# Optimization experiments

Hardware: AMD Instinct MI355X
Metric: run time of the kernel (lower is better)

Reference implementation:

```python
import jax
import jax.numpy as jnp
from jax import lax

D_MODEL = 1024
BATCH = 8
SEQ = 2048
DEPTH = 4
DEC_BATCH = 128
DEC_SEQ = 4

N_MEM = 256
RW_HEADS = 12
RW_HEAD = 64
D_RW = RW_HEADS * RW_HEAD
W_LORA = 64
A_LORA = 64
V_LORA = 32
G_LORA = 128
RW_COLS = 3 * D_RW + W_LORA + A_LORA + G_LORA
GN_EPS = 64e-5
LRU_BLOCKS = 12
LRU_BW = 64
D_LRU = LRU_BLOCKS * LRU_BW
CONV_W = 4
LRU_C = 8.0
XA_HEADS = 4
XA_HEAD = 128
D_XA = XA_HEADS * XA_HEAD
N_BRANCH = 3
D_IN = RW_COLS + 2 * D_LRU + D_XA + N_BRANCH * D_MODEL
IN_SPLITS = (RW_COLS, RW_COLS + D_LRU, RW_COLS + 2 * D_LRU, RW_COLS + 2 * D_LRU + D_XA)
RW_SPLITS = (D_RW, 2 * D_RW, 3 * D_RW, 3 * D_RW + W_LORA, 3 * D_RW + W_LORA + A_LORA)
D_FF = ((-(-8 * D_MODEL // 3) + 255) // 256) * 256
ALPHA = (2 * DEPTH) ** 0.25
BETA = (8 * DEPTH) ** -0.25
LN_EPS = 1e-5


f32 = jnp.float32


def _layer_norm(x, g, b, eps=LN_EPS):
    xf = x.astype(f32)
    mu = jnp.mean(xf, axis=-1, keepdims=True)
    var = jnp.mean(jnp.square(xf - mu), axis=-1, keepdims=True)
    return ((xf - mu) * lax.rsqrt(var + eps) * g.astype(f32) + b.astype(f32)).astype(x.dtype)


def _token_shift(p, prev, mu):
    p_prev = jnp.concatenate([prev[:, None].astype(p.dtype), p[:, :-1]], axis=1)
    return p + (p_prev - p) * mu


def _wkv7_scan(r, decay, k, v, kk, a, s0):
    def step(S, inp):
        r_t, w_t, k_t, v_t, kk_t, a_t = inp
        sa = jnp.einsum('bhvk,bhk->bhv', S, -kk_t)
        S = (S * w_t[:, :, None, :] + sa[..., None] * (kk_t * a_t)[:, :, None, :]
             + v_t[..., None] * k_t[:, :, None, :])
        y = jnp.einsum('bhvk,bhk->bhv', S, r_t)
        return S, y
    xs = tuple(jnp.moveaxis(t.astype(f32), 1, 0) for t in (r, decay, k, v, kk, a))
    S, ys = lax.scan(step, s0.astype(f32), xs)
    return jnp.moveaxis(ys, 0, 1), S


def _rwkv7_branch(l, p_rw, shift_prev, s0, v_first, P):
    B, T, _ = p_rw.shape
    xs = _token_shift(p_rw, shift_prev, P['rw_mu'][l])
    r, k, v, wd, ad, gd = jnp.split(xs, RW_SPLITS, axis=-1)
    w = -jax.nn.softplus(-(P['rw_w0'][l] + jnp.tanh(wd) @ P['rw_w2'][l])) - 0.5
    decay = jnp.exp(-jnp.exp(w.astype(f32)))
    a = jax.nn.sigmoid(P['rw_a0'][l] + ad @ P['rw_a2'][l])
    g = jax.nn.sigmoid(gd) @ P['rw_g2'][l]
    if l == 0:
        v_first = v
    else:
        j = l - 1
        v = v + (v_first - v) * jax.nn.sigmoid(P['rw_v0'][j] + (v @ P['rw_v1'][j]) @ P['rw_v2'][j])
    heads = lambda t: t.reshape(B, T, RW_HEADS, RW_HEAD)
    kk = heads(k * P['rw_kk'][l]).astype(f32)
    kk = kk / jnp.maximum(jnp.sqrt(jnp.sum(kk * kk, axis=-1, keepdims=True)), 1e-12)
    k = k * (1 + (a - 1) * P['rw_ka'][l])
    rh, kh, vh = heads(r), heads(k), heads(v)
    y, s_new = _wkv7_scan(rh, heads(decay), kh, vh, kk, heads(a), s0)
    y = _layer_norm(y.astype(p_rw.dtype), P['rw_gn_g'][l].reshape(RW_HEADS, RW_HEAD),
                    P['rw_gn_b'][l].reshape(RW_HEADS, RW_HEAD), GN_EPS)
    bonus = jnp.sum(rh * kh * P['rw_rk'][l], axis=-1, keepdims=True) * vh
    out = ((y + bonus).reshape(B, T, D_RW) * g) @ P['w_rw_out'][l]
    return out, v_first, s_new.astype(p_rw.dtype)


def _lin_combine(c1, c2):
    a1, u1 = c1
    a2, u2 = c2
    return a1 * a2, a2 * u1 + u2


def _rglru_branch(l, p_lx, p_lg, conv_buf, h0, P):
    B, T, _ = p_lx.shape
    xpad = jnp.concatenate([conv_buf.astype(p_lx.dtype), p_lx], axis=1)
    w = P['lru_conv_w'][l]
    xc = P['lru_conv_b'][l] + w[CONV_W - 1] * p_lx
    for j in range(CONV_W - 1):
        xc = xc + w[j] * xpad[:, j:j + T]
    xh = xc.reshape(B, T, LRU_BLOCKS, LRU_BW)
    rg = jax.nn.sigmoid(jnp.einsum('btni,nij->btnj', xh, P['lru_w_rg'][l])
                        + P['lru_b_rg'][l].reshape(LRU_BLOCKS, LRU_BW))
    ig = jax.nn.sigmoid(jnp.einsum('btni,nij->btnj', xh, P['lru_w_ig'][l])
                        + P['lru_b_ig'][l].reshape(LRU_BLOCKS, LRU_BW))
    log_a = -LRU_C * rg.astype(f32) * jax.nn.softplus(
        -P['lru_lambda'][l].astype(f32)).reshape(LRU_BLOCKS, LRU_BW)
    a = jnp.exp(log_a).reshape(B, T, D_LRU)
    u = (jnp.sqrt(-jnp.expm1(2.0 * log_a)) * (ig * xh).astype(f32)).reshape(B, T, D_LRU)
    a_cum, u_cum = lax.associative_scan(_lin_combine, (a, u), axis=1)
    h = a_cum * h0.astype(f32)[:, None] + u_cum
    out = (h.astype(p_lg.dtype) * jax.nn.gelu(p_lg)) @ P['w_lru_out'][l]
    return out, xpad[:, T:], h[:, -1].astype(p_lx.dtype)


def _memory_branch(l, q, mem_k, mem_v, P):
    B, T, _ = q.shape
    qh = q.reshape(B, T, XA_HEADS, XA_HEAD)
    s = jnp.einsum('bthd,bmhd->bhtm', qh, mem_k.astype(q.dtype)).astype(f32) * (XA_HEAD ** -0.5)
    p = jax.nn.softmax(s, axis=-1).astype(q.dtype)
    o = jnp.einsum('bhtm,bmhd->bthd', p, mem_v.astype(q.dtype)).reshape(B, T, D_XA)
    return o @ P['w_xa_out'][l]


def _layer(l, x, mem_k, mem_v, shift_prev, s0, conv_buf, h0, v_first, P):
    proj = x @ P['w_in'][l]
    p_rw, p_lx, p_lg, q, gates = jnp.split(proj, IN_SPLITS, axis=-1)
    o_rw, v_first, s_new = _rwkv7_branch(l, p_rw, shift_prev, s0, v_first, P)
    o_lru, conv_new, h_new = _rglru_branch(l, p_lx, p_lg, conv_buf, h0, P)
    o_xa = _memory_branch(l, q, mem_k, mem_v, P)
    g_rw, g_lru, g_xa = jnp.split(jax.nn.sigmoid(gates), N_BRANCH, axis=-1)
    mix = (g_rw * o_rw + g_lru * o_lru + g_xa * o_xa) @ P['w_o'][l]
    x = _layer_norm(ALPHA * x + mix, P['ln1_g'][l], P['ln1_b'][l])
    u, gt = jnp.split(x @ P['w_ffn_in'][l], 2, axis=-1)
    ffn = (jax.nn.silu(gt) * u) @ P['w_ffn_out'][l]
    x = _layer_norm(ALPHA * x + ffn, P['ln2_g'][l], P['ln2_b'][l])
    return x, v_first, p_rw[:, -1], s_new, conv_new, h_new


def _trunk(x, mem_k, mem_v, shift, wkv, conv, h, P):
    v_first = None
    n_sh, n_wkv, n_conv, n_h = [], [], [], []
    for l in range(DEPTH):
        x, v_first, s_sh, s_wkv, s_conv, s_h = _layer(
            l, x, mem_k[l], mem_v[l], shift[l], wkv[l], conv[l], h[l], v_first, P)
        n_sh.append(s_sh)
        n_wkv.append(s_wkv)
        n_conv.append(s_conv)
        n_h.append(s_h)
    return x, jnp.stack(n_sh), jnp.stack(n_wkv), jnp.stack(n_conv), jnp.stack(n_h)


def _nrm(k, shape, scale):
    return jax.random.normal(k, shape, f32) * scale


def setup_inputs(seed: int = 0) -> dict:
    key = jax.random.key(seed)
    ks = iter(jax.random.split(key, 48))
    nk = lambda: next(ks)
    u_lam = jax.random.uniform(nk(), (DEPTH, D_LRU), f32, 0.9, 0.999)
    s_lam = u_lam ** (1.0 / LRU_C)
    d = {}
    d['x_prompt'] = _nrm(nk(), (BATCH, SEQ, D_MODEL), 1.0)
    d['x_sample'] = _nrm(nk(), (DEC_BATCH, DEC_SEQ, D_MODEL), 1.0)
    d['mem_prompt'] = _nrm(nk(), (BATCH, N_MEM, D_MODEL), 1.0)
    d['state_rwkv_shift'] = _nrm(nk(), (DEPTH, DEC_BATCH, RW_COLS), 1.0)
    d['state_rwkv_wkv'] = _nrm(nk(), (DEPTH, DEC_BATCH, RW_HEADS, RW_HEAD, RW_HEAD), 0.3)
    d['state_lru_conv'] = _nrm(nk(), (DEPTH, DEC_BATCH, CONV_W - 1, D_LRU), 1.0)
    d['state_lru_h'] = _nrm(nk(), (DEPTH, DEC_BATCH, D_LRU), 0.5)
    d['cache_mem_k'] = _nrm(nk(), (DEPTH, DEC_BATCH, N_MEM, XA_HEADS, XA_HEAD), 1.0)
    d['cache_mem_v'] = _nrm(nk(), (DEPTH, DEC_BATCH, N_MEM, XA_HEADS, XA_HEAD), 1.0)
    d['w_in'] = _nrm(nk(), (DEPTH, D_MODEL, D_IN), D_MODEL ** -0.5)
    d['rw_mu'] = jax.random.uniform(nk(), (DEPTH, RW_COLS), f32, 0.0, 1.0)
    d['rw_w0'] = jax.random.uniform(nk(), (DEPTH, D_RW), f32, -4.0, 1.0)
    d['rw_w2'] = _nrm(nk(), (DEPTH, W_LORA, D_RW), 0.5 * W_LORA ** -0.5)
    d['rw_a0'] = _nrm(nk(), (DEPTH, D_RW), 0.5)
    d['rw_a2'] = _nrm(nk(), (DEPTH, A_LORA, D_RW), A_LORA ** -0.5)
    d['rw_g2'] = _nrm(nk(), (DEPTH, G_LORA, D_RW), G_LORA ** -0.5)
    d['rw_v0'] = _nrm(nk(), (DEPTH - 1, D_RW), 0.5)
    d['rw_v1'] = _nrm(nk(), (DEPTH - 1, D_RW, V_LORA), D_RW ** -0.5)
    d['rw_v2'] = _nrm(nk(), (DEPTH - 1, V_LORA, D_RW), V_LORA ** -0.5)
    d['rw_kk'] = 0.85 + _nrm(nk(), (DEPTH, D_RW), 0.05)
    d['rw_ka'] = 1.0 + _nrm(nk(), (DEPTH, D_RW), 0.05)
    d['rw_rk'] = _nrm(nk(), (DEPTH, RW_HEADS, RW_HEAD), 0.1)
    d['rw_gn_g'] = 1.0 + _nrm(nk(), (DEPTH, D_RW), 0.02)
    d['rw_gn_b'] = _nrm(nk(), (DEPTH, D_RW), 0.02)
    d['w_rw_out'] = _nrm(nk(), (DEPTH, D_RW, D_MODEL), D_RW ** -0.5)
    d['lru_conv_w'] = _nrm(nk(), (DEPTH, CONV_W, D_LRU), CONV_W ** -0.5)
    d['lru_conv_b'] = _nrm(nk(), (DEPTH, D_LRU), 0.02)
    d['lru_w_rg'] = _nrm(nk(), (DEPTH, LRU_BLOCKS, LRU_BW, LRU_BW), LRU_BW ** -0.5)
    d['lru_b_rg'] = _nrm(nk(), (DEPTH, D_LRU), 0.1)
    d['lru_w_ig'] = _nrm(nk(), (DEPTH, LRU_BLOCKS, LRU_BW, LRU_BW), LRU_BW ** -0.5)
    d['lru_b_ig'] = _nrm(nk(), (DEPTH, D_LRU), 0.1)
    d['lru_lambda'] = jnp.log(s_lam) - jnp.log1p(-s_lam)
    d['w_lru_out'] = _nrm(nk(), (DEPTH, D_LRU, D_MODEL), D_LRU ** -0.5)
    d['w_mem_kv'] = _nrm(nk(), (DEPTH, D_MODEL, 2 * D_XA), D_MODEL ** -0.5)
    d['w_xa_out'] = _nrm(nk(), (DEPTH, D_XA, D_MODEL), D_XA ** -0.5)
    d['w_o'] = _nrm(nk(), (DEPTH, D_MODEL, D_MODEL), BETA * D_MODEL ** -0.5)
    d['ln1_g'] = 1.0 + _nrm(nk(), (DEPTH, D_MODEL), 0.02)
    d['ln1_b'] = _nrm(nk(), (DEPTH, D_MODEL), 0.02)
    d['w_ffn_in'] = _nrm(nk(), (DEPTH, D_MODEL, 2 * D_FF), D_MODEL ** -0.5)
    d['w_ffn_out'] = _nrm(nk(), (DEPTH, D_FF, D_MODEL), BETA * D_FF ** -0.5)
# ... rest of the reference not shown
```

## Files before the change

kernel.hip:

```cpp
#include <hip/hip_runtime.h>
#include <hip/hip_cooperative_groups.h>
#include <cstdio>
#include <type_traits>
namespace cg = cooperative_groups;

typedef unsigned short bf16_t;
typedef __attribute__((ext_vector_type(8))) short bf16x8;
typedef __attribute__((ext_vector_type(4))) float f32x4;

constexpr int D = 1024, MP = 16384, MS = 512, MT = 16896, NL = 4;
constexpr int DIN = 7680, DRW = 768, DLRU = 768, DXA = 512, DFF = 2816, RWC = 2560;
constexpr int C_LX = 2560, C_LG = 3328, C_Q = 4096, C_G = 4608;
constexpr int NSEQ = 136;
constexpr float ALPHA = 1.681792830507429f;

constexpr size_t O_Y = 0;
constexpr size_t O_SHP = O_Y + (size_t)MT * D;
constexpr size_t O_WKVP = O_SHP + (size_t)NL * 8 * RWC;
constexpr size_t O_CONVP = O_WKVP + (size_t)NL * 8 * 12 * 64 * 64;
constexpr size_t O_HP = O_CONVP + (size_t)NL * 8 * 3 * DLRU;
constexpr size_t O_MKP = O_HP + (size_t)NL * 8 * DLRU;
constexpr size_t O_MVP = O_MKP + (size_t)NL * 8 * 256 * 512;
constexpr size_t O_SHS = O_MVP + (size_t)NL * 8 * 256 * 512;
constexpr size_t O_WKVS = O_SHS + (size_t)NL * 128 * RWC;
// ... 217 lines not shown
                                          int K, int m0, int n0, char* lds, f32x4 (&acc)[MTW][NTW]) {
  constexpr int SB = GEMM_STAGE_BYTES(MTW, NTW), NLD = GEMM_NLD(MTW, NTW);
  static_assert(NLD == 4 || NLD == 3, "vmcnt immediates below assume 3 or 4 loads per k-step");
  const int TX = tid_();
  const int lane = TX & 63, wv = TX >> 6;
  const int wr = wv >> 1, wc = wv & 1, fr = lane & 15, fq = lane >> 4;
  const int obs = lane * 16;
  const int ob = obs ^ (((obs >> 9) & 1) << 5);
  const int srow = wv * 16 + (ob >> 6), scol = (ob & 63) >> 1;
  const bf16_t* ga = A + (size_t)(m0 + srow) * lda + scol;
  const bf16_t* gb0 = Bt + (size_t)(n0 + gemm_brow<NTW>(wv, ob >> 6)) * ldb + scol;
  const bf16_t* gb1 = Bt + (size_t)(n0 + gemm_brow<NTW>(wv + 4, ob >> 6)) * ldb + scol;
  char* wbase = lds + wv * 1024;
  const int fo = swz(fr, fq * 16);
  const unsigned lbase = (unsigned)(unsigned long)((__attribute__((address_space(3))) char*)lds);
  const unsigned a_off = lbase + (wr * MTW) * 1024 + fo, b_off = lbase + MTW * 2048 + (wc * NTW) * 1024 + fo;
  const int nk = K >> 5;
  for (int kt = 0; kt < nk; ++kt) {
    if (kt + 2 < nk) { if (NLD == 4) asm volatile("s_waitcnt vmcnt(8)" ::: "memory"); else asm volatile("s_waitcnt vmcnt(6)" ::: "memory"); }
    else if (kt + 1 < nk) { if (NLD == 4) asm volatile("s_waitcnt vmcnt(4)" ::: "memory"); else asm volatile("s_waitcnt vmcnt(3)" ::: "memory"); }
    else asm volatile("s_waitcnt vmcnt(0)" ::: "memory");
    __builtin_amdgcn_s_barrier();
    asm volatile("" ::: "memory");
    static_assert(MTW == 4, "fragment read block below is written for 4 m-tiles per wave");
    const unsigned sa_ = a_off + (kt & 3) * SB, sb_ = b_off + (kt & 3) * SB;
    bf16x8 af[MTW], bfr[NTW];
    af[0] = lds_rd128<0>(sa_); af[1] = lds_rd128<1024>(sa_); af[2] = lds_rd128<2048>(sa_); af[3] = lds_rd128<3072>(sa_);
    bfr[0] = lds_rd128<0>(sb_); bfr[1] = lds_rd128<1024>(sb_);
    if constexpr (NTW == 4) { bfr[2] = lds_rd128<2048>(sb_); bfr[3] = lds_rd128<3072>(sb_); }
    if (kt + 3 < nk) gemm_issue<MTW, NTW>(ga, lda, gb0, gb1, kt + 3, wbase + ((kt + 3) & 3) * SB);
    if constexpr (NTW == 4)
      asm volatile("s_waitcnt lgkmcnt(0)" : "+v"(af[0]), "+v"(af[1]), "+v"(af[2]), "+v"(af[3]), "+v"(bfr[0]), "+v"(bfr[1]), "+v"(bfr[2]), "+v"(bfr[3]) :: "memory");
    else
      asm volatile("s_waitcnt lgkmcnt(0)" : "+v"(af[0]), "+v"(af[1]), "+v"(af[2]), "+v"(af[3]), "+v"(bfr[0]), "+v"(bfr[1]) :: "memory");
#pragma unroll
    for (int mt = 0; mt < MTW; ++mt)
#pragma unroll
      for (int nt = 0; nt < NTW; ++nt) acc[mt][nt] = MFMA(bfr[nt], af[mt], acc[mt][nt]);
  }
  asm volatile("s_waitcnt lgkmcnt(0)" ::: "memory");
  __builtin_amdgcn_s_barrier();
  asm volatile("" ::: "memory");
}

template <int MTW, int NTW>
__device__ __forceinline__ void gemm_main(const bf16_t* __restrict__ A, int lda, const bf16_t* __restrict__ Bt, int ldb,
                                          int K, int m0, int n0, char* lds, f32x4 (&acc)[MTW][NTW]) {
  gemm_prologue<MTW, NTW>(A, lda, Bt, ldb, m0, n0, lds);
  gemm_loop<MTW, NTW>(A, lda, Bt, ldb, K, m0, n0, lds, acc);
}

__device__ __forceinline__ uint4 pack8(const f32x4& a, const f32x4& b) {
  uint4 o;
  o.x = (unsigned)f2bf(a[0]) | ((unsigned)f2bf(a[1]) << 16);
  o.y = (unsigned)f2bf(a[2]) | ((unsigned)f2bf(a[3]) << 16);
  o.z = (unsigned)f2bf(b[0]) | ((unsigned)f2bf(b[1]) << 16);
  o.w = (unsigned)f2bf(b[2]) | ((unsigned)f2bf(b[3]) << 16);
  return o;
}

struct TileIter {
  int L, Lend, step;
};
__device__ __forceinline__ TileIter tile_iter(int ntiles) {
  const int G = (int)gridDim.x, b = (int)blockIdx.x;
  TileIter it;
  if ((G & 7) == 0) {
    const int tpx = (ntiles + 7) >> 3, x = b & 7;
    it.L = x * tpx + (b >> 3);
    it.Lend = min(ntiles, (x + 1) * tpx);
    it.step = G >> 3;
  } else {
    it.L = b; it.Lend = ntiles; it.step = G;
  }
  return it;
}
__device__ __forceinline__ void tile_mn(int L, int nM, int nN, int& m, int& n) {
  const int full = (nM >> 3) * 8 * nN;
  if (L < full) {
    const int band = L / (8 * nN), r = L % (8 * nN);
    n = r >> 3; m = band * 8 + (r & 7);
  } else {
    const int rem = nM & 7, r = L - full;
    n = r / rem; m = (nM >> 3) * 8 + r % rem;
  }
}

template <int MTW, int NTW>
__device__ __forceinline__ void zero_acc(f32x4 (&acc)[MTW][NTW]) {
#pragma unroll
  for (int a = 0; a < MTW; ++a)
#pragma unroll
    for (int b = 0; b < NTW; ++b) acc[a][b] = f32x4{0.f, 0.f, 0.f, 0.f};
}

__device__ void transpose_tile(const float* __restrict__ W, int ldw, bf16_t* __restrict__ Wt, int ldt, int k0, int n0,
                               int perm, char* lds) {
  const int TX = tid_();
  float* tile = (float*)lds;
  const int tid = TX;
  const int c = tid & 63, r0 = tid >> 6;
#pragma unroll
  for (int r = 0; r < 16; ++r) {
    int row = r * 4 + r0;
    tile[row * 65 + c] = W[(size_t)(k0 + row) * ldw + n0 + c];
  }
  __syncthreads();
#pragma unroll
  for (int r = 0; r < 16; ++r) {
    int n = n0 + r * 4 + r0;
    int np = n;
    if (perm) {
      if (n < DFF) np = (n >> 3) * 16 + (n & 7);
      else { int j = n - DFF; np = (j >> 3) * 16 + 8 + (j & 7); }
    }
    Wt[(size_t)np * ldt + k0 + c] = f2bf(tile[c * 65 + (r * 4 + r0)]);
  }
  __syncthreads();
}

__device__ __forceinline__ void convert_job(const float* __restrict__ src, bf16_t* __restrict__ dst, int K, int N, int nmat,
                                            int perm, int& start, char* lds) {
  const int tk = K / 64, tn = N / 64;
  const int ntiles = nmat * tk * tn;
  const int G = (int)gridDim.x;
  const int first = (((int)blockIdx.x - start) % G + G) % G;
  for (int i = first; i < ntiles; i += G) {
    const int mat = i / (tk * tn), r = i % (tk * tn);
    const int kt = r / tn, nt = r % tn;
    transpose_tile(src + (size_t)mat * K * N, N, dst + (size_t)mat * K * N, K, kt * 64, nt * 64, perm, lds);
  }
  start += ntiles;
}

__device__ void phase_convert(const Params& p, char* lds) {
  const int TX = tid_();
  char* ws = p.ws;
  int start = 0;
  convert_job(p.in[I_WIN], (bf16_t*)(ws + W_IN), 1024, 7680, NL, 0, start, lds);
  convert_job(p.in[I_WFFNIN], (bf16_t*)(ws + W_FFNIN), 1024, 5632, NL, 1, start, lds);
  convert_job(p.in[I_WFFNOUT], (bf16_t*)(ws + W_FFNOUT), 2816, 1024, NL, 0, start, lds);
  convert_job(p.in[I_WRWOUT], (bf16_t*)(ws + W_RWOUT), 768, 1024, NL, 0, start, lds);
  convert_job(p.in[I_WLRUOUT], (bf16_t*)(ws + W_LRUOUT), 768, 1024, NL, 0, start, lds);
  convert_job(p.in[I_WXAOUT], (bf16_t*)(ws + W_XAOUT), 512, 1024, NL, 0, start, lds);
  convert_job(p.in[I_WO], (bf16_t*)(ws + W_O), 1024, 1024, NL, 0, start, lds);
  convert_job(p.in[I_WMEMKV], (bf16_t*)(ws + W_MEMKV), 1024, 1024, NL, 0, start, lds);
  convert_job(p.in[I_W2], (bf16_t*)(ws + W_W2T), 64, 768, NL, 0, start, lds);
  convert_job(p.in[I_A2], (bf16_t*)(ws + W_A2T), 64, 768, NL, 0, start, lds);
  convert_job(p.in[I_G2], (bf16_t*)(ws + W_G2T), 128, 768, NL, 0, start, lds);
  convert_job(p.in[I_WRG], (bf16_t*)(ws + W_RGT), 64, 64, NL * 12, 0, start, lds);
  convert_job(p.in[I_WIG], (bf16_t*)(ws + W_IGT), 64, 64, NL * 12, 0, start, lds);
  const size_t gtid = (size_t)blockIdx.x * 256 + TX, gsz = (size_t)gridDim.x * 256;
  {
    float4* xf = (float4*)(ws + B_XF);
    uint2* xb = (uint2*)(ws + B_XB);
    const float4* xp = (const float4*)p.in[I_XP];
    const float4* xs = (const float4*)p.in[I_XS];
    const size_t np4 = (size_t)MP * D / 4, nt4 = (size_t)MT * D / 4;
    for (size_t i = gtid; i < nt4; i += gsz) {
      float4 v = (i < np4) ? xp[i] : xs[i - np4];
      xf[i] = v;
      uint2 o;
      o.x = (unsigned)f2bf(v.x) | ((unsigned)f2bf(v.y) << 16);
      o.y = (unsigned)f2bf(v.z) | ((unsigned)f2bf(v.w) << 16);
      xb[i] = o;
    }
  }
  {
    uint2* mb = (uint2*)(ws + B_MEMB);
    const float4* m = (const float4*)p.in[I_MEM];
    const size_t n4 = (size_t)2048 * D / 4;
    for (size_t i = gtid; i < n4; i += gsz) {
      float4 v = m[i];
      uint2 o;
      o.x = (unsigned)f2bf(v.x) | ((unsigned)f2bf(v.y) << 16);
      o.y = (unsigned)f2bf(v.z) | ((unsigned)f2bf(v.w) << 16);
      mb[i] = o;
    }
  }
  {
    bf16_t* v1t = (bf16_t*)(ws + W_V1T);
    const float* v1 = p.in[I_V1];
    for (size_t i = gtid; i < (size_t)3 * 768 * 32; i += gsz) {
      int j = (int)(i / (768 * 32)), r = (int)(i % (768 * 32));
      int n = r / 768, k = r % 768;
      v1t[i] = f2bf(v1[(size_t)j * 768 * 32 + (size_t)k * 32 + n]);
    }
  }
  {
    bf16_t* v2t = (bf16_t*)(ws + W_V2T);
    const float* v2 = p.in[I_V2];
    for (size_t i = gtid; i < (size_t)3 * 768 * 32; i += gsz) {
      int j = (int)(i / (768 * 32)), r = (int)(i % (768 * 32));
      int n = r / 32, k = r % 32;
      v2t[i] = f2bf(v2[(size_t)j * 32 * 768 + (size_t)k * 768 + n]);
    }
  }
}

struct ProjTile { const bf16_t* A; const bf16_t* Bt; int m0, n0, ll; bool main; };
__device__ __forceinline__ ProjTile proj_tile(const Params& p, int l, int tile, int nextra) {
  char* ws = p.ws;
  ProjTile t;
  if (tile >= nextra) {
    int tm, tn;
    tile_mn(tile - nextra, MT / 128, DIN / 128, tm, tn);
    t.A = (const bf16_t*)(ws + B_XB); t.Bt = (const bf16_t*)(ws + W_IN) + (size_t)l * DIN * D;
    t.m0 = tm * 128; t.n0 = tn * 128; t.ll = l; t.main = true;
  } else {
    const int ll = tile / 128, r = tile % 128;
    t.A = (const bf16_t*)(ws + B_MEMB); t.Bt = (const bf16_t*)(ws + W_MEMKV) + (size_t)ll * D * D;
    t.m0 = (r / 8) * 128; t.n0 = (r % 8) * 128; t.ll = ll; t.main = false;
  }
  return t;
}

__device__ void phase_proj(const Params& p, int l, char* lds) {
  const int TX = tid_();
  char* ws = p.ws;
  bf16_t* proj = (bf16_t*)(ws + B_PROJ);
  const int lane = TX & 63, wv = TX >> 6, wr = wv >> 1, wc = wv & 1, fr = lane & 15, fq = lane >> 4;
  const int ntiles = (MT / 128) * (DIN / 128);
  const int nextra = (l == 0) ? NL * 16 * 8 : 0;
  TileIter it = tile_iter(ntiles + nextra);
  bool have = it.L < it.Lend;
  ProjTile cur;
  if (have) { cur = proj_tile(p, l, it.L, nextra); gemm_prologue<4, 4>(cur.A, D, cur.Bt, D, cur.m0, cur.n0, lds); }
  while (have) {
    f32x4 acc[4][4];
    zero_acc(acc);
    gemm_loop<4, 4>(cur.A, D, cur.Bt, D, D, cur.m0, cur.n0, lds, acc);
    const int Ln = it.L + it.step;
    const bool hn = Ln < it.Lend;
    ProjTile nxt = cur;
    if (hn) { nxt = proj_tile(p, l, Ln, nextra); gemm_prologue<4, 4>(nxt.A, D, nxt.Bt, D, nxt.m0, nxt.n0, lds); }
    const int m0 = cur.m0, n0 = cur.n0;
    if (cur.main) {
#pragma unroll
      for (int mt = 0; mt < 4; ++mt) {
        const int row = m0 + wr * 64 + mt * 16 + fr, col = n0 + wc * 64 + fq * 16;
        uint4* dst = (uint4*)(proj + (size_t)row * DIN + col);
        dst[0] = pack8(acc[mt][0], acc[mt][1]);
        dst[1] = pack8(acc[mt][2], acc[mt][3]);
      }
    } else {
      const int ll = cur.ll;
      bf16_t* kb = (bf16_t*)(ws + B_KB);
      bf16_t* vtb = (bf16_t*)(ws + B_VTB);
#pragma unroll
      for (int mt = 0; mt < 4; ++mt)
#pragma unroll
        for (int nt = 0; nt < 4; ++nt)
#pragma unroll
          for (int i = 0; i < 4; ++i) {
            int row = m0 + wr * 64 + mt * 16 + fr, col = n0 + wc * 64 + fq * 16 + nt * 4 + i;
            int b = row >> 8, key = row & 255;
            float v = acc[mt][nt][i];
            if (col < 512) {
              p.out[O_MKP + ((size_t)(ll * 8 + b) * 256 + key) * 512 + col] = v;
              kb[((size_t)(ll * 8 + b) * 256 + key) * 512 + col] = f2bf(v);
            } else {
              int c2 = col - 512, h = c2 >> 7, d = c2 & 127;
              p.out[O_MVP + ((size_t)(ll * 8 + b) * 256 + key) * 512 + c2] = v;
              vtb[(((size_t)(ll * 8 + b) * 4 + h) * 128 + d) * 256 + key] = f2bf(v);
            }
          }
    }
    it.L = Ln; have = hn; cur = nxt;
  }
}

__device__ __forceinline__ float prw_prev(const Params& p, const bf16_t* proj, int l, int tok, int seq, int t, int c) {
  if (t > 0) return bf2f(proj[(size_t)(tok - 1) * DIN + c]);
  if (seq >= 8) return p.in[I_SSHIFT][((size_t)l * 128 + (seq - 8)) * RWC + c];
  return 0.f;
}
__device__ __forceinline__ float plx_back(const Params& p, const bf16_t* proj, int l, int tok, int seq, int t, int j, int ch) {
  if (t - j >= 0) return bf2f(proj[(size_t)(tok - j) * DIN + C_LX + ch]);
  if (seq >= 8) return p.in[I_SCONV][(((size_t)l * 128 + (seq - 8)) * 3 + (3 + t - j)) * DLRU + ch];
  return 0.f;
}

__device__ __forceinline__ float2 ld_bf2(const bf16_t* p) {
  const unsigned u = *(const unsigned*)p;
  return make_float2(__uint_as_float(u << 16), __uint_as_float(u & 0xffff0000u));
}
__device__ __forceinline__ unsigned pk_bf2(float a, float b) { return (unsigned)f2bf(a) | ((unsigned)f2bf(b) << 16); }
__device__ __forceinline__ float2 prw_prev2(const Params& p, const bf16_t* proj, int l, int tok, int seq, int t, int c) {
  if (t > 0) return ld_bf2(proj + (size_t)(tok - 1) * DIN + c);
  if (seq >= 8) return *(const float2*)(p.in[I_SSHIFT] + ((size_t)l * 128 + (seq - 8)) * RWC + c);
  return make_float2(0.f, 0.f);
}
__device__ __forceinline__ float2 plx_back2(const Params& p, const bf16_t* proj, int l, int tok, int seq, int t, int j, int ch) {
  if (t - j >= 0) return ld_bf2(proj + (size_t)(tok - j) * DIN + C_LX + ch);
  if (seq >= 8) return *(const float2*)(p.in[I_SCONV] + (((size_t)l * 128 + (seq - 8)) * 3 + (3 + t - j)) * DLRU + ch);
  return make_float2(0.f, 0.f);
}

__device__ void phase_prep(const Params& p, int l, char* lds) {
  const int TX = tid_();
  char* ws = p.ws;
  const bf16_t* proj = (const bf16_t*)(ws + B_PROJ);
  bf16_t* L = (bf16_t*)(ws + B_LBUF);
  bf16_t* XC = (bf16_t*)(ws + B_ALRU);
  float* ubuf = (float*)(ws + B_UBUF);
  bf16_t* vmid = (bf16_t*)(ws + B_VMID);
  const float* mu = p.in[I_MU] + (size_t)l * RWC;
  const float* cw = p.in[I_CONVW] + (size_t)l * 4 * DLRU;
  const float* cb = p.in[I_CONVB] + (size_t)l * DLRU;
  const int tid = TX, lane = tid & 63, wv = tid >> 6, fr = lane & 15, fq = lane >> 4;
  for (int item = blockIdx.x; item < MT / 16; item += gridDim.x) {
    const int tokb = item * 16;
    auto body = [&](auto interior_tag) {
    constexpr bool INTR = decltype(interior_tag)::value;
// ... 619 lines not shown
  char* ws = p.ws;
  const int tid = TX, lane = tid & 63, wv = tid >> 6;
  const bf16_t* proj = (const bf16_t*)(ws + B_PROJ);
  bf16_t* axa = (bf16_t*)(ws + B_AXA);
  const int tok0 = MP + b * 4;
  float* q = (float*)lds;
  float* pr = q + 512;
  float* red = pr + 1024;
  float* part = red + 32;
  __syncthreads();
  for (int i = tid; i < 512; i += 256) q[i] = bf2f(proj[(size_t)(tok0 + (i >> 7)) * DIN + C_Q + h * 128 + (i & 127)]);
  __syncthreads();
  const float* kc = p.in[I_CK] + (((size_t)l * 128 + b) * 256 + tid) * 512 + h * 128;
  float s0 = 0.f, s1 = 0.f, s2 = 0.f, s3 = 0.f;
#pragma unroll 4
  for (int d = 0; d < 128; d += 4) {
    const float4 kv = *(const float4*)(kc + d);
    const float4 q0 = *(const float4*)(q + d), q1 = *(const float4*)(q + 128 + d), q2 = *(const float4*)(q + 256 + d),
                 q3 = *(const float4*)(q + 384 + d);
    s0 += kv.x * q0.x + kv.y * q0.y + kv.z * q0.z + kv.w * q0.w;
    s1 += kv.x * q1.x + kv.y * q1.y + kv.z * q1.z + kv.w * q1.w;
    s2 += kv.x * q2.x + kv.y * q2.y + kv.z * q2.z + kv.w * q2.w;
    s3 += kv.x * q3.x + kv.y * q3.y + kv.z * q3.z + kv.w * q3.w;
  }
  const float scale = 0.08838834764831845f;
  s0 *= scale; s1 *= scale; s2 *= scale; s3 *= scale;
  float m0 = s0, m1 = s1, m2 = s2, m3 = s3;
#pragma unroll
  for (int m = 1; m < 64; m <<= 1) {
    m0 = fmaxf(m0, __shfl_xor(m0, m, 64)); m1 = fmaxf(m1, __shfl_xor(m1, m, 64));
    m2 = fmaxf(m2, __shfl_xor(m2, m, 64)); m3 = fmaxf(m3, __shfl_xor(m3, m, 64));
  }
  if (lane == 0) { red[wv * 4 + 0] = m0; red[wv * 4 + 1] = m1; red[wv * 4 + 2] = m2; red[wv * 4 + 3] = m3; }
  __syncthreads();
  m0 = fmaxf(fmaxf(red[0], red[4]), fmaxf(red[8], red[12]));
  m1 = fmaxf(fmaxf(red[1], red[5]), fmaxf(red[9], red[13]));
  m2 = fmaxf(fmaxf(red[2], red[6]), fmaxf(red[10], red[14]));
  m3 = fmaxf(fmaxf(red[3], red[7]), fmaxf(red[11], red[15]));
  const float e0 = __expf(s0 - m0), e1 = __expf(s1 - m1), e2 = __expf(s2 - m2), e3 = __expf(s3 - m3);
  pr[tid] = e0; pr[256 + tid] = e1; pr[512 + tid] = e2; pr[768 + tid] = e3;
  float t0 = wave_sum(e0), t1 = wave_sum(e1), t2 = wave_sum(e2), t3 = wave_sum(e3);
  if (lane == 0) { red[16 + wv * 4 + 0] = t0; red[16 + wv * 4 + 1] = t1; red[16 + wv * 4 + 2] = t2; red[16 + wv * 4 + 3] = t3; }
  __syncthreads();
  const float z0 = red[16] + red[20] + red[24] + red[28], z1 = red[17] + red[21] + red[25] + red[29];
  const float z2 = red[18] + red[22] + red[26] + red[30], z3 = red[19] + red[23] + red[27] + red[31];
  const int d = tid & 127, half = tid >> 7;
  const float* vc = p.in[I_CV] + (((size_t)l * 128 + b) * 256 + half * 128) * 512 + h * 128 + d;
  float o0 = 0.f, o1 = 0.f, o2 = 0.f, o3 = 0.f;
#pragma unroll 8
  for (int k = 0; k < 128; ++k) {
    const float vv = vc[(size_t)k * 512];
    const int key = half * 128 + k;
    o0 += pr[key] * vv; o1 += pr[256 + key] * vv; o2 += pr[512 + key] * vv; o3 += pr[768 + key] * vv;
  }
  if (half == 1) { part[d] = o0; part[128 + d] = o1; part[256 + d] = o2; part[384 + d] = o3; }
  __syncthreads();
  if (half == 0) {
    o0 += part[d]; o1 += part[128 + d]; o2 += part[256 + d]; o3 += part[384 + d];
    axa[(size_t)(tok0 + 0) * DXA + h * 128 + d] = f2bf(o0 / z0);
    axa[(size_t)(tok0 + 1) * DXA + h * 128 + d] = f2bf(o1 / z1);
    axa[(size_t)(tok0 + 2) * DXA + h * 128 + d] = f2bf(o2 / z2);
    axa[(size_t)(tok0 + 3) * DXA + h * 128 + d] = f2bf(o3 / z3);
  }
  __syncthreads();
}

__device__ void phase_mix(const Params& p, int l, char* lds, int* s_item) {
  const int TX = tid_();
  int* cnt = (int*)(p.ws + B_CNT) + l;
  constexpr int N_WKVP = 96 * 4, N_LRUP = 8 * 24, N_ATTP = 1024, N_WKVS = 128 * 12, N_LRUS = 384, N_ATTS = 512;
  constexpr int E1 = N_WKVP, E2 = E1 + N_LRUP, E3 = E2 + N_ATTP, E4 = E3 + N_WKVS, E5 = E4 + N_LRUS, E6 = E5 + N_ATTS;
  for (;;) {
    __syncthreads();
    if (TX == 0) *s_item = atomicAdd(cnt, 1);
    __syncthreads();
    const int it = *s_item;
    if (it >= E6) break;
    if (it < E1) {
      const int qt = it & 3, bh = it >> 2;
      wkv_scan_item(p, l, bh / 12, bh % 12, qt, lds);
    } else if (it < E2) {
      const int j = it - E1;
      lru_scan_prompt_item(p, l, j / 24, j % 24, lds);
    } else if (it < E3) {
      const int j = it - E2;
      attn_prompt_item(p, l, j >> 7, (j >> 5) & 3, j & 31, lds);
    } else if (it < E4) {
      const int j = it - E3;
      wkv_scan_item(p, l, 8 + j / 12, j % 12, -1, lds);
    } else if (it < E5) {
      const int j = it - E4;
      lru_scan_item(p, l, 8 + j / 3, j % 3);
    } else {
      const int j = it - E5;
      attn_sample_item(p, l, j >> 2, j & 3, lds);
    }
  }
}

__device__ void phase_post(const Params& p, int l) {
  const int TX = tid_();
  char* ws = p.ws;
  const int lane = TX & 63, wv = TX >> 6;
  const float* ybuf = (const float*)(ws + B_YBUF);
  const float* cbuf = (const float*)(ws + B_CBUF);
  const bf16_t* gbuf = (const bf16_t*)(ws + B_GBUF);
  const char* scan = ws + B_SCAN;
  const float* hbuf = (const float*)(ws + B_UBUF);
  const bf16_t* proj = (const bf16_t*)(ws + B_PROJ);
  bf16_t* arw = (bf16_t*)(ws + B_ARW);
  bf16_t* alru = (bf16_t*)(ws + B_ALRU);
  const float* gng = p.in[I_GNG] + (size_t)l * DRW;
  const float* gnb = p.in[I_GNB] + (size_t)l * DRW;
  for (int t4 = blockIdx.x; t4 < MT / 4; t4 += gridDim.x) {
    const int tok = t4 * 4 + wv;
#pragma unroll
    for (int ps = 0; ps < 3; ++ps) {
      const int c = ps * 256 + lane * 4, h = c >> 6;
      const float4 y = *(const float4*)(ybuf + (size_t)tok * DRW + c);
      const float mean = red16_sum(y.x + y.y + y.z + y.w) * (1.f / 64.f);
      const float d0 = y.x - mean, d1 = y.y - mean, d2 = y.z - mean, d3 = y.w - mean;
      const float var = red16_sum(d0 * d0 + d1 * d1 + d2 * d2 + d3 * d3) * (1.f / 64.f);
      const float rs = rsqrtf(var + 64e-5f);
      const float4 gg = *(const float4*)(gng + c), gb = *(const float4*)(gnb + c);
      const float c3 = cbuf[((size_t)tok * 12 + h) * 4 + 2];
      const uint2 vq = *(const uint2*)(scan + ((size_t)tok * 12 + h) * 896 + 768 + (c & 63) * 2);
      const uint2 gq = *(const uint2*)(gbuf + (size_t)tok * DRW + c);
      const float v0 = __uint_as_float(vq.x << 16), v1 = __uint_as_float(vq.x & 0xffff0000u);
      const float v2 = __uint_as_float(vq.y << 16), v3 = __uint_as_float(vq.y & 0xffff0000u);
      const float g0 = __uint_as_float(gq.x << 16), g1 = __uint_as_float(gq.x & 0xffff0000u);
      const float g2 = __uint_as_float(gq.y << 16), g3 = __uint_as_float(gq.y & 0xffff0000u);
      uint2 o;
      o.x = pk_bf2((d0 * rs * gg.x + gb.x + c3 * v0) * g0, (d1 * rs * gg.y + gb.y + c3 * v1) * g1);
      o.y = pk_bf2((d2 * rs * gg.z + gb.z + c3 * v2) * g2, (d3 * rs * gg.w + gb.w + c3 * v3) * g3);
      *(uint2*)(arw + (size_t)tok * DRW + c) = o;
      const float4 hv = *(const float4*)(hbuf + (size_t)tok * DLRU + c);
      const uint2 xq = *(const uint2*)(proj + (size_t)tok * DIN + C_LG + c);
      float x[4] = {__uint_as_float(xq.x << 16), __uint_as_float(xq.x & 0xffff0000u), __uint_as_float(xq.y << 16), __uint_as_float(xq.y & 0xffff0000u)};
      float ge[4];
#pragma unroll
      for (int i = 0; i < 4; ++i) {
        const float u = 0.7978845608028654f * (x[i] + 0.044715f * x[i] * x[i] * x[i]);
        const float th = 1.f - 2.f / (1.f + __expf(2.f * u));
        ge[i] = 0.5f * x[i] * (1.f + th);
      }
      uint2 o2;
      o2.x = pk_bf2(hv.x * ge[0], hv.y * ge[1]);
      o2.y = pk_bf2(hv.z * ge[2], hv.w * ge[3]);
      *(uint2*)(alru + (size_t)tok * DLRU + c) = o2;
    }
  }
}

__device__ void phase_merge(const Params& p, int l, char* lds) {
  const int TX = tid_();
  char* ws = p.ws;
  const bf16_t* proj = (const bf16_t*)(ws + B_PROJ);
  bf16_t* mixin = (bf16_t*)(ws + B_MIXIN);
  const int lane = TX & 63, wv = TX >> 6, wr = wv >> 1, wc = wv & 1, fr = lane & 15, fq = lane >> 4;
  const int ntiles = (MT / 128) * 16;
  for (TileIter it = tile_iter(ntiles); it.L < it.Lend; it.L += it.step) {
    int tm, tn;
    tile_mn(it.L, MT / 128, 16, tm, tn);
    const int m0 = tm * 128, n0 = tn * 64;
    f32x4 sum[4][2], acc[4][2];
    zero_acc(sum);
#pragma unroll 1
    for (int br = 0; br < 3; ++br) {
      zero_acc(acc);
      const bf16_t* A; const bf16_t* Bt; int K;
      if (br == 0) { A = (const bf16_t*)(ws + B_ARW); Bt = (const bf16_t*)(ws + W_RWOUT) + (size_t)l * D * DRW; K = DRW; }
      else if (br == 1) { A = (const bf16_t*)(ws + B_ALRU); Bt = (const bf16_t*)(ws + W_LRUOUT) + (size_t)l * D * DLRU; K = DLRU; }
      else { A = (const bf16_t*)(ws + B_AXA); Bt = (const bf16_t*)(ws + W_XAOUT) + (size_t)l * D * DXA; K = DXA; }
      gemm_main<4, 2>(A, K, Bt, K, K, m0, n0, lds, acc);
#pragma unroll
      for (int mt = 0; mt < 4; ++mt) {
        const int row = m0 + wr * 64 + mt * 16 + fr, col = n0 + wc * 32 + fq * 8;
        const uint4 gq = *(const uint4*)(proj + (size_t)row * DIN + C_G + br * D + col);
        const unsigned gw[4] = {gq.x, gq.y, gq.z, gq.w};
#pragma unroll
        for (int nt = 0; nt < 2; ++nt)
#pragma unroll
          for (int i = 0; i < 4; ++i) {
            const unsigned w = gw[nt * 2 + (i >> 1)];
            const float gv = __uint_as_float((i & 1) ? (w & 0xffff0000u) : (w << 16));
            sum[mt][nt][i] += sigmoidf_(gv) * acc[mt][nt][i];
          }
      }
    }
#pragma unroll
    for (int mt = 0; mt < 4; ++mt) {
      const int row = m0 + wr * 64 + mt * 16 + fr, col = n0 + wc * 32 + fq * 8;
      *(uint4*)(mixin + (size_t)row * D + col) = pack8(sum[mt][0], sum[mt][1]);
    }
  }
}

__device__ void phase_resid_gemm(const Params& p, const bf16_t* A, const bf16_t* Bt, int K, char* lds) {
  const int TX = tid_();
  char* ws = p.ws;
  const float* xf = (const float*)(ws + B_XF);
  float* t = p.out + O_Y;
  const int lane = TX & 63, wv = TX >> 6, wr = wv >> 1, wc = wv & 1, fr = lane & 15, fq = lane >> 4;
  const int ntiles = (MT / 128) * 8;
  TileIter it = tile_iter(ntiles);
  bool have = it.L < it.Lend;
  int m0 = 0, n0 = 0;
  if (have) { int tm, tn; tile_mn(it.L, MT / 128, 8, tm, tn); m0 = tm * 128; n0 = tn * 128; gemm_prologue<4, 4>(A, K, Bt, K, m0, n0, lds); }
  while (have) {
    f32x4 acc[4][4];
    zero_acc(acc);
    gemm_loop<4, 4>(A, K, Bt, K, K, m0, n0, lds, acc);
    float4 xv[4][4];
#pragma unroll
    for (int mt = 0; mt < 4; ++mt) {
      const float4* xs = (const float4*)(xf + (size_t)(m0 + wr * 64 + mt * 16 + fr) * D + n0 + wc * 64 + fq * 16);
#pragma unroll
      for (int nt = 0; nt < 4; ++nt) xv[mt][nt] = xs[nt];
    }
    const int Ln = it.L + it.step;
    const bool hn = Ln < it.Lend;
    int m1 = m0, n1 = n0;
    if (hn) { int tm, tn; tile_mn(Ln, MT / 128, 8, tm, tn); m1 = tm * 128; n1 = tn * 128; gemm_prologue<4, 4>(A, K, Bt, K, m1, n1, lds); }
#pragma unroll
    for (int mt = 0; mt < 4; ++mt) {
      float4* ts = (float4*)(t + (size_t)(m0 + wr * 64 + mt * 16 + fr) * D + n0 + wc * 64 + fq * 16);
#pragma unroll
      for (int nt = 0; nt < 4; ++nt)
        ts[nt] = make_float4(ALPHA * xv[mt][nt].x + acc[mt][nt][0], ALPHA * xv[mt][nt].y + acc[mt][nt][1],
                             ALPHA * xv[mt][nt].z + acc[mt][nt][2], ALPHA * xv[mt][nt].w + acc[mt][nt][3]);
    }
    it.L = Ln; have = hn; m0 = m1; n0 = n1;
  }
}

__device__ void phase_ln(const Params& p, const float* g, const float* bta, bool final_out) {
  const int TX = tid_();
  char* ws = p.ws;
  const int lane = TX & 63, wv = TX >> 6;
  float* t = p.out + O_Y;
  float* xf = (float*)(ws + B_XF);
  bf16_t* xb = (bf16_t*)(ws + B_XB);
  for (int r4 = blockIdx.x; r4 < MT / 4; r4 += gridDim.x) {
    const int row = r4 * 4 + wv;
    float4 v[4];
    float s = 0.f;
#pragma unroll
    for (int j = 0; j < 4; ++j) {
      v[j] = *(const float4*)(t + (size_t)row * D + j * 256 + lane * 4);
      s += v[j].x + v[j].y + v[j].z + v[j].w;
    }
    const float mean = wave_sum(s) * (1.f / 1024.f);
    float q = 0.f;
#pragma unroll
    for (int j = 0; j < 4; ++j) {
      v[j].x -= mean; v[j].y -= mean; v[j].z -= mean; v[j].w -= mean;
      q += v[j].x * v[j].x + v[j].y * v[j].y + v[j].z * v[j].z + v[j].w * v[j].w;
    }
    const float rstd = rsqrtf(wave_sum(q) * (1.f / 1024.f) + 1e-5f);
#pragma unroll
    for (int j = 0; j < 4; ++j) {
      const int c = j * 256 + lane * 4;
      const float4 gg = *(const float4*)(g + c), bb = *(const float4*)(bta + c);
      float4 o;
      o.x = v[j].x * rstd * gg.x + bb.x; o.y = v[j].y * rstd * gg.y + bb.y;
      o.z = v[j].z * rstd * gg.z + bb.z; o.w = v[j].w * rstd * gg.w + bb.w;
      if (final_out) {
        *(float4*)(t + (size_t)row * D + c) = o;
      } else {
        *(float4*)(xf + (size_t)row * D + c) = o;
        uint2 ob;
        ob.x = (unsigned)f2bf(o.x) | ((unsigned)f2bf(o.y) << 16);
        ob.y = (unsigned)f2bf(o.z) | ((unsigned)f2bf(o.w) << 16);
        *(uint2*)(xb + (size_t)row * D + c) = ob;
      }
    }
  }
}

__device__ void phase_ffn_in(const Params& p, int l, char* lds) {
  const int TX = tid_();
  char* ws = p.ws;
  const bf16_t* xb = (const bf16_t*)(ws + B_XB);
  const bf16_t* wt = (const bf16_t*)(ws + W_FFNIN) + (size_t)l * 2 * DFF * D;
  bf16_t* act = (bf16_t*)(ws + B_ACT);
  const int lane = TX & 63, wv = TX >> 6, wr = wv >> 1, wc = wv & 1, fr = lane & 15, fq = lane >> 4;
  const int nN = 2 * DFF / 128, ntiles = (MT / 128) * nN;
  TileIter it = tile_iter(ntiles);
  bool have = it.L < it.Lend;
  int m0 = 0, n0 = 0;
  if (have) { int tm, tn; tile_mn(it.L, MT / 128, nN, tm, tn); m0 = tm * 128; n0 = tn * 128; gemm_prologue<4, 4>(xb, D, wt, D, m0, n0, lds); }
  while (have) {
    f32x4 acc[4][4];
    zero_acc(acc);
    gemm_loop<4, 4>(xb, D, wt, D, D, m0, n0, lds, acc);
    const int Ln = it.L + it.step;
    const bool hn = Ln < it.Lend;
    int m1 = m0, n1 = n0;
    if (hn) { int tm, tn; tile_mn(Ln, MT / 128, nN, tm, tn); m1 = tm * 128; n1 = tn * 128; gemm_prologue<4, 4>(xb, D, wt, D, m1, n1, lds); }
    const int jb = (n0 + wc * 64 + fq * 16) / 2;
#pragma unroll
    for (int mt = 0; mt < 4; ++mt) {
      const int row = m0 + wr * 64 + mt * 16 + fr;
      f32x4 o0, o1;
#pragma unroll
      for (int i = 0; i < 4; ++i) {
        const float g0 = acc[mt][2][i], g1 = acc[mt][3][i];
        o0[i] = g0 * sigmoidf_(g0) * acc[mt][0][i];
        o1[i] = g1 * sigmoidf_(g1) * acc[mt][1][i];
      }
      *(uint4*)(act + (size_t)row * DFF + jb) = pack8(o0, o1);
    }
    it.L = Ln; have = hn; m0 = m1; n0 = n1;
  }
}

__global__ void __launch_bounds__(256, 2) fwd_megakernel(Params p) {
  cg::grid_group grid = cg::this_grid();
  __shared__ __attribute__((aligned(1024))) char lds[LDS_BYTES];
  __shared__ int s_item;
  __shared__ uint4 xb_words;
  char* ws = p.ws;
  if (threadIdx.x == 0) xb_words = make_uint4(0u, 0u, 0u, 0u);
  __syncthreads();
  XcdBarrier xb = xcd_barrier_post((unsigned*)(ws + B_BAR), (volatile LAS unsigned*)&xb_words);
  constexpr int NPH = 1 + NL * 11;
#pragma unroll 1
  for (int ph = 0; ph < NPH; ++ph) {
    int phl = ph;
    asm volatile("" : "+s"(phl));
    if (phl == 0) {
      phase_convert(p, lds);
    } else {
      const int l = (phl - 1) / 11, k = (phl - 1) % 11;
      switch (k) {
        case 0: phase_proj(p, l, lds); break;
        case 1: phase_prep(p, l, lds); break;
        case 2: phase_lora(p, l, lds); break;
        case 3: phase_mix(p, l, lds, &s_item); break;
        case 4: phase_post(p, l); break;
        case 5: phase_merge(p, l, lds); break;
        case 6: phase_resid_gemm(p, (const bf16_t*)(ws + B_MIXIN), (const bf16_t*)(ws + W_O) + (size_t)l * D * D, D, lds); break;
        case 7: phase_ln(p, p.in[I_LN1G] + (size_t)l * D, p.in[I_LN1B] + (size_t)l * D, false); break;
        case 8: phase_ffn_in(p, l, lds); break;
        case 9: phase_resid_gemm(p, (const bf16_t*)(ws + B_ACT), (const bf16_t*)(ws + W_FFNOUT) + (size_t)l * D * DFF, DFF, lds); break;
        default: phase_ln(p, p.in[I_LN2G] + (size_t)l * D, p.in[I_LN2B] + (size_t)l * D, l == NL - 1); break;
      }
    }
    if (ph + 1 < NPH) { if (ph == 0) grid.sync(); else xcd_barrier(xb); }
  }
}

extern "C" void kernel_launch(void* const* d_in, const int* in_sizes, int n_in, void* d_out, int out_size, void* d_ws,
                              size_t ws_size, hipStream_t stream) {
  static int grid_blocks = 0;
  if (!grid_blocks) {
    int dev = 0, cus = 0, per_cu = 0;
    (void)hipGetDevice(&dev);
    (void)hipDeviceGetAttribute(&cus, hipDeviceAttributeMultiprocessorCount, dev);
    (void)hipOccupancyMaxActiveBlocksPerMultiprocessor(&per_cu, fwd_megakernel, 256, 0);
    if (per_cu > 2) per_cu = 2;
    if (per_cu < 1) per_cu = 1;
    grid_blocks = cus * per_cu;
  }
  if (ws_size < WS_NEED || n_in < 42) {
    fprintf(stderr, "workspace too small: %zu < %zu\n", ws_size, (size_t)WS_NEED);
    return;
  }
  (void)hipMemsetAsync((char*)d_ws + B_CNT, 0, 256 + BAR_BYTES, stream);
  Params p{};
  for (int i = 0; i < 42; ++i) p.in[i] = (const float*)d_in[i];
  p.out = (float*)d_out;
  p.ws = (char*)d_ws;
  void* args[] = {&p};
  hipError_t e = hipLaunchCooperativeKernel((void*)fwd_megakernel, dim3(grid_blocks), dim3(256), args, 0, stream);
  if (e != hipSuccess) fprintf(stderr, "cooperative launch failed: %s (grid %d)\n", hipGetErrorString(e), grid_blocks);
}
```

Before: 9.604 ms.

## Keep residual stream in bf16 only and pipeline merge GEMM branches

The fp32 copy of the residual stream is dropped. The residual GEMM epilogue now reads the bf16 activations and writes a bf16 pre-norm buffer, and LayerNorm reads that buffer and writes only bf16, except for the final fp32 output. This roughly halves the residual and LN memory traffic but adds bf16 rounding to the residual path, which could affect accuracy. Separately, the merge phase is restructured so the next branch or tile's GEMM prologue is issued before the current epilogue, overlapping loads across the three branch GEMMs.

```diff
diff --git a/kernel.hip b/kernel.hip
--- a/kernel.hip
+++ b/kernel.hip
@@ -393,14 +393,12 @@
   convert_job(p.in[I_WIG], (bf16_t*)(ws + W_IGT), 64, 64, NL * 12, 0, start, lds);
   const size_t gtid = (size_t)blockIdx.x * 256 + TX, gsz = (size_t)gridDim.x * 256;
   {
-    float4* xf = (float4*)(ws + B_XF);
     uint2* xb = (uint2*)(ws + B_XB);
     const float4* xp = (const float4*)p.in[I_XP];
     const float4* xs = (const float4*)p.in[I_XS];
     const size_t np4 = (size_t)MP * D / 4, nt4 = (size_t)MT * D / 4;
     for (size_t i = gtid; i < nt4; i += gsz) {
       float4 v = (i < np4) ? xp[i] : xs[i - np4];
-      xf[i] = v;
       uint2 o;
       o.x = (unsigned)f2bf(v.x) | ((unsigned)f2bf(v.y) << 16);
       o.y = (unsigned)f2bf(v.z) | ((unsigned)f2bf(v.w) << 16);
@@ -1326,6 +1324,12 @@
   }
 }
 
+__device__ __forceinline__ void merge_ops(char* ws, int l, int br, const bf16_t*& A, const bf16_t*& Bt, int& K) {
+  if (br == 0) { A = (const bf16_t*)(ws + B_ARW); Bt = (const bf16_t*)(ws + W_RWOUT) + (size_t)l * D * DRW; K = DRW; }
+  else if (br == 1) { A = (const bf16_t*)(ws + B_ALRU); Bt = (const bf16_t*)(ws + W_LRUOUT) + (size_t)l * D * DLRU; K = DLRU; }
+  else { A = (const bf16_t*)(ws + B_AXA); Bt = (const bf16_t*)(ws + W_XAOUT) + (size_t)l * D * DXA; K = DXA; }
+}
+
 __device__ void phase_merge(const Params& p, int l, char* lds) {
   const int TX = tid_();
   char* ws = p.ws;
@@ -1333,48 +1337,65 @@
   bf16_t* mixin = (bf16_t*)(ws + B_MIXIN);
   const int lane = TX & 63, wv = TX >> 6, wr = wv >> 1, wc = wv & 1, fr = lane & 15, fq = lane >> 4;
   const int ntiles = (MT / 128) * 16;
-  for (TileIter it = tile_iter(ntiles); it.L < it.Lend; it.L += it.step) {
-    int tm, tn;
-    tile_mn(it.L, MT / 128, 16, tm, tn);
-    const int m0 = tm * 128, n0 = tn * 64;
-    f32x4 sum[4][2], acc[4][2];
-    zero_acc(sum);
-#pragma unroll 1
-    for (int br = 0; br < 3; ++br) {
-      zero_acc(acc);
-      const bf16_t* A; const bf16_t* Bt; int K;
-      if (br == 0) { A = (const bf16_t*)(ws + B_ARW); Bt = (const bf16_t*)(ws + W_RWOUT) + (size_t)l * D * DRW; K = DRW; }
-      else if (br == 1) { A = (const bf16_t*)(ws + B_ALRU); Bt = (const bf16_t*)(ws + W_LRUOUT) + (size_t)l * D * DLRU; K = DLRU; }
-      else { A = (const bf16_t*)(ws + B_AXA); Bt = (const bf16_t*)(ws + W_XAOUT) + (size_t)l * D * DXA; K = DXA; }
-      gemm_main<4, 2>(A, K, Bt, K, K, m0, n0, lds, acc);
+  TileIter it = tile_iter(ntiles);
+  int L = it.L, br = 0;
+  bool have = L < it.Lend;
+  int m0 = 0, n0 = 0;
+  const bf16_t* A = nullptr; const bf16_t* Bt = nullptr; int K = 0;
+  if (have) {
+    int tm, tn; tile_mn(L, MT / 128, 16, tm, tn); m0 = tm * 128; n0 = tn * 64;
+    merge_ops(ws, l, 0, A, Bt, K);
+    gemm_prologue<4, 2>(A, K, Bt, K, m0, n0, lds);
+  }
+  f32x4 sum[4][2];
+  zero_acc(sum);
+  while (have) {
+    f32x4 acc[4][2];
+    zero_acc(acc);
+    gemm_loop<4, 2>(A, K, Bt, K, K, m0, n0, lds, acc);
+    uint4 gq[4];
+#pragma unroll
+    for (int mt = 0; mt < 4; ++mt)
+      gq[mt] = *(const uint4*)(proj + (size_t)(m0 + wr * 64 + mt * 16 + fr) * DIN + C_G + br * D + n0 + wc * 32 + fq * 8);
+    int nbr = br + 1, nL = L;
+    if (nbr == 3) { nbr = 0; nL = L + it.step; }
+    const bool hn = nL < it.Lend;
+    int m1 = m0, n1 = n0;
+    const bf16_t* A1 = A; const bf16_t* Bt1 = Bt; int K1 = K;
+    if (hn) {
+      if (nbr == 0) { int tm, tn; tile_mn(nL, MT / 128, 16, tm, tn); m1 = tm * 128; n1 = tn * 64; }
+      merge_ops(ws, l, nbr, A1, Bt1, K1);
+      gemm_prologue<4, 2>(A1, K1, Bt1, K1, m1, n1, lds);
+    }
+#pragma unroll
+    for (int mt = 0; mt < 4; ++mt) {
+      const unsigned gw[4] = {gq[mt].x, gq[mt].y, gq[mt].z, gq[mt].w};
+#pragma unroll
+      for (int nt = 0; nt < 2; ++nt)
+#pragma unroll
+        for (int i = 0; i < 4; ++i) {
+          const unsigned w = gw[nt * 2 + (i >> 1)];
+          const float gv = __uint_as_float((i & 1) ? (w & 0xffff0000u) : (w << 16));
+          sum[mt][nt][i] += sigmoidf_(gv) * acc[mt][nt][i];
+        }
+    }
+    if (br == 2) {
 #pragma unroll
       for (int mt = 0; mt < 4; ++mt) {
         const int row = m0 + wr * 64 + mt * 16 + fr, col = n0 + wc * 32 + fq * 8;
-        const uint4 gq = *(const uint4*)(proj + (size_t)row * DIN + C_G + br * D + col);
-        const unsigned gw[4] = {gq.x, gq.y, gq.z, gq.w};
-#pragma unroll
-        for (int nt = 0; nt < 2; ++nt)
-#pragma unroll
-          for (int i = 0; i < 4; ++i) {
-            const unsigned w = gw[nt * 2 + (i >> 1)];
-            const float gv = __uint_as_float((i & 1) ? (w & 0xffff0000u) : (w << 16));
-            sum[mt][nt][i] += sigmoidf_(gv) * acc[mt][nt][i];
-          }
-      }
-    }
-#pragma unroll
-    for (int mt = 0; mt < 4; ++mt) {
-      const int row = m0 + wr * 64 + mt * 16 + fr, col = n0 + wc * 32 + fq * 8;
-      *(uint4*)(mixin + (size_t)row * D + col) = pack8(sum[mt][0], sum[mt][1]);
-    }
+        *(uint4*)(mixin + (size_t)row * D + col) = pack8(sum[mt][0], sum[mt][1]);
+      }
+      zero_acc(sum);
+    }
+    L = nL; br = nbr; have = hn; m0 = m1; n0 = n1; A = A1; Bt = Bt1; K = K1;
   }
 }
 
 __device__ void phase_resid_gemm(const Params& p, const bf16_t* A, const bf16_t* Bt, int K, char* lds) {
   const int TX = tid_();
   char* ws = p.ws;
-  const float* xf = (const float*)(ws + B_XF);
-  float* t = p.out + O_Y;
+  const bf16_t* xb = (const bf16_t*)(ws + B_XB);
+  bf16_t* t = (bf16_t*)(ws + B_XF);
   const int lane = TX & 63, wv = TX >> 6, wr = wv >> 1, wc = wv & 1, fr = lane & 15, fq = lane >> 4;
   const int ntiles = (MT / 128) * 8;
   TileIter it = tile_iter(ntiles);
@@ -1385,12 +1406,12 @@
     f32x4 acc[4][4];
     zero_acc(acc);
     gemm_loop<4, 4>(A, K, Bt, K, K, m0, n0, lds, acc);
-    float4 xv[4][4];
+    uint4 xq[4][2];
 #pragma unroll
     for (int mt = 0; mt < 4; ++mt) {
-      const float4* xs = (const float4*)(xf + (size_t)(m0 + wr * 64 + mt * 16 + fr) * D + n0 + wc * 64 + fq * 16);
-#pragma unroll
-      for (int nt = 0; nt < 4; ++nt) xv[mt][nt] = xs[nt];
+      const uint4* xs = (const uint4*)(xb + (size_t)(m0 + wr * 64 + mt * 16 + fr) * D + n0 + wc * 64 + fq * 16);
+      xq[mt][0] = xs[0];
+      xq[mt][1] = xs[1];
     }
     const int Ln = it.L + it.step;
     const bool hn = Ln < it.Lend;
@@ -1398,11 +1419,19 @@
     if (hn) { int tm, tn; tile_mn(Ln, MT / 128, 8, tm, tn); m1 = tm * 128; n1 = tn * 128; gemm_prologue<4, 4>(A, K, Bt, K, m1, n1, lds); }
 #pragma unroll
     for (int mt = 0; mt < 4; ++mt) {
-      float4* ts = (float4*)(t + (size_t)(m0 + wr * 64 + mt * 16 + fr) * D + n0 + wc * 64 + fq * 16);
-#pragma unroll
-      for (int nt = 0; nt < 4; ++nt)
-        ts[nt] = make_float4(ALPHA * xv[mt][nt].x + acc[mt][nt][0], ALPHA * xv[mt][nt].y + acc[mt][nt][1],
-                             ALPHA * xv[mt][nt].z + acc[mt][nt][2], ALPHA * xv[mt][nt].w + acc[mt][nt][3]);
+      uint4* ts = (uint4*)(t + (size_t)(m0 + wr * 64 + mt * 16 + fr) * D + n0 + wc * 64 + fq * 16);
+      f32x4 o[4];
+#pragma unroll
+      for (int nt = 0; nt < 4; ++nt) {
+        const uint4 q = xq[mt][nt >> 1];
+        const unsigned w0 = (nt & 1) ? q.z : q.x, w1 = (nt & 1) ? q.w : q.y;
+        o[nt][0] = ALPHA * __uint_as_float(w0 << 16) + acc[mt][nt][0];
+        o[nt][1] = ALPHA * __uint_as_float(w0 & 0xffff0000u) + acc[mt][nt][1];
+        o[nt][2] = ALPHA * __uint_as_float(w1 << 16) + acc[mt][nt][2];
+        o[nt][3] = ALPHA * __uint_as_float(w1 & 0xffff0000u) + acc[mt][nt][3];
+      }
+      ts[0] = pack8(o[0], o[1]);
+      ts[1] = pack8(o[2], o[3]);
     }
     it.L = Ln; have = hn; m0 = m1; n0 = n1;
   }
@@ -1412,8 +1441,8 @@
   const int TX = tid_();
   char* ws = p.ws;
   const int lane = TX & 63, wv = TX >> 6;
-  float* t = p.out + O_Y;
-  float* xf = (float*)(ws + B_XF);
+  const bf16_t* t = (const bf16_t*)(ws + B_XF);
+  float* yout = p.out + O_Y;
   bf16_t* xb = (bf16_t*)(ws + B_XB);
   for (int r4 = blockIdx.x; r4 < MT / 4; r4 += gridDim.x) {
     const int row = r4 * 4 + wv;
@@ -1421,7 +1450,8 @@
     float s = 0.f;
 #pragma unroll
     for (int j = 0; j < 4; ++j) {
-      v[j] = *(const float4*)(t + (size_t)row * D + j * 256 + lane * 4);
+      const uint2 q = *(const uint2*)(t + (size_t)row * D + j * 256 + lane * 4);
+      v[j] = make_float4(__uint_as_float(q.x << 16), __uint_as_float(q.x & 0xffff0000u), __uint_as_float(q.y << 16), __uint_as_float(q.y & 0xffff0000u));
       s += v[j].x + v[j].y + v[j].z + v[j].w;
     }
     const float mean = wave_sum(s) * (1.f / 1024.f);
@@ -1440,9 +1470,8 @@
       o.x = v[j].x * rstd * gg.x + bb.x; o.y = v[j].y * rstd * gg.y + bb.y;
       o.z = v[j].z * rstd * gg.z + bb.z; o.w = v[j].w * rstd * gg.w + bb.w;
       if (final_out) {
-        *(float4*)(t + (size_t)row * D + c) = o;
+        *(float4*)(yout + (size_t)row * D + c) = o;
       } else {
-        *(float4*)(xf + (size_t)row * D + c) = o;
         uint2 ob;
         ob.x = (unsigned)f2bf(o.x) | ((unsigned)f2bf(o.y) << 16);
         ob.y = (unsigned)f2bf(o.z) | ((unsigned)f2bf(o.w) << 16);
```

Measured after the change: 9.303 ms. 1.03x faster.
